# Optimization experiments

Measured on AMD Instinct MI355X. Metric: run time of the kernel, lower is better.

Reference implementation:

```python
"""Two-layer interleaved hybrid decoder trunk.

Layer 0: pre-RMSNorm -> stick-breaking attention (strictly causal, no positional
         encoding) -> residual; pre-RMSNorm -> causal depthwise-conv gated MLP -> residual.
Layer 1: pre-RMSNorm -> DSA-style sparse attention (lightning indexer, top-k key
         gather, QK-norm + rotary, causal) -> residual; pre-RMSNorm -> conv gated MLP -> residual.

Input  x: (BATCH, SEQ, D_MODEL) float32
Output  : (BATCH, SEQ, D_MODEL)
"""
import math
import jax, jax.numpy as jnp
from jax import lax

D_MODEL = 2048
BATCH = 4
SEQ = 2048
DEPTH = 2

N_MIXERS = 2
N_HEADS = 16
HEAD_DIM = D_MODEL // N_HEADS
DSA_KV_HEADS = 4
DSA_GROUP = N_HEADS // DSA_KV_HEADS
IDX_HEADS = 16
IDX_DIM = 128
TOPK_MAX = 256
Q_BLOCK = 128
D_FF = 5632
CONV_WIDTH = 3
ROPE_THETA = 10000.0
NORM_EPS = 1e-6
N_A_LAYERS = (DEPTH + 1) // 2
N_B_LAYERS = DEPTH // 2

DSA_Q_COLS = N_HEADS * HEAD_DIM
DSA_KV_COLS = DSA_KV_HEADS * HEAD_DIM
DSA_QI_COLS = IDX_HEADS * IDX_DIM
DSA_KI_COLS = IDX_DIM
DSA_WI_COLS = IDX_HEADS
DSA_IN_COLS = DSA_Q_COLS + 2 * DSA_KV_COLS + DSA_QI_COLS + DSA_KI_COLS + DSA_WI_COLS


def _rmsnorm(x, g):
    xf = x.astype(jnp.float32)
    y = xf * lax.rsqrt(jnp.mean(xf * xf, axis=-1, keepdims=True) + NORM_EPS)
    return (y * g.astype(jnp.float32)).astype(x.dtype)


def _rope_tables(seq_len, dim):
    inv_freq = 1.0 / (ROPE_THETA ** (jnp.arange(0, dim, 2, dtype=jnp.float32) / dim))
    ang = jnp.arange(seq_len, dtype=jnp.float32)[:, None] * inv_freq[None, :]
    return jnp.cos(ang), jnp.sin(ang)


def _rope(x, cos, sin):
    half = x.shape[-1] // 2
    shp = (x.shape[1],) + (1,) * (x.ndim - 3) + (half,)
    c = cos.reshape(shp).astype(x.dtype)
    s = sin.reshape(shp).astype(x.dtype)
    x1, x2 = x[..., :half], x[..., half:]
    return jnp.concatenate([x1 * c - x2 * s, x2 * c + x1 * s], axis=-1)


def _stick_breaking_attention(h, w_qkv, w_o):
    B, S, _ = h.shape
    qkv = (h @ w_qkv).reshape(B, S, 3, N_HEADS, HEAD_DIM)
    q = qkv[:, :, 0].transpose(0, 2, 1, 3)
    k = qkv[:, :, 1].transpose(0, 2, 1, 3)
    v = qkv[:, :, 2].transpose(0, 2, 1, 3)
    nb = S // Q_BLOCK
    q_blocks = q.reshape(B, N_HEADS, nb, Q_BLOCK, HEAD_DIM).transpose(2, 0, 1, 3, 4)
    s_pos = jnp.arange(S)
    scale = 1.0 / math.sqrt(HEAD_DIM)

    def one_block(args):
        qb, bi = args
        t_pos = bi * Q_BLOCK + jnp.arange(Q_BLOCK)
        z = jnp.einsum('bhtd,bhsd->bhts', qb, k).astype(jnp.float32) * scale
        mask = (s_pos[None, :] < t_pos[:, None])[None, None]
        neg_log_1m_beta = jnp.where(mask, jax.nn.softplus(z), 0.0)
        between = lax.cumsum(neg_log_1m_beta, axis=3, reverse=True) - neg_log_1m_beta
        log_a = jax.nn.log_sigmoid(z) - between
        a = jnp.where(mask, jnp.exp(log_a), 0.0)
        return jnp.einsum('bhts,bhsd->bhtd', a.astype(v.dtype), v)

    out = lax.map(one_block, (q_blocks, jnp.arange(nb)))
    out = out.transpose(1, 0, 3, 2, 4).reshape(B, S, N_HEADS * HEAD_DIM)
    return out @ w_o


def _dsa_attention(h, w_in, q_norm_g, k_norm_g, ik_norm_g, w_o):
    B, S, _ = h.shape
    proj = h @ w_in
    o0 = DSA_Q_COLS
    o1 = o0 + DSA_KV_COLS
    o2 = o1 + DSA_KV_COLS
    o3 = o2 + DSA_QI_COLS
    o4 = o3 + DSA_KI_COLS
    q = proj[..., :o0].reshape(B, S, N_HEADS, HEAD_DIM)
    k = proj[..., o0:o1].reshape(B, S, DSA_KV_HEADS, HEAD_DIM)
    v = proj[..., o1:o2].reshape(B, S, DSA_KV_HEADS, HEAD_DIM)
    qi = proj[..., o2:o3].reshape(B, S, IDX_HEADS, IDX_DIM)
    ki = proj[..., o3:o4]
    wi = proj[..., o4:]

    cos, sin = _rope_tables(S, HEAD_DIM)
    q = _rope(_rmsnorm(q, q_norm_g), cos, sin)
    k = _rope(_rmsnorm(k, k_norm_g), cos, sin)
    cos_i, sin_i = _rope_tables(S, IDX_DIM)
    qi = _rope(qi, cos_i, sin_i)
    ki = _rope(_rmsnorm(ki, ik_norm_g), cos_i, sin_i)

    topk = min(TOPK_MAX, S // 4)
    nb = S // Q_BLOCK
    q_b = q.reshape(B, nb, Q_BLOCK, N_HEADS, HEAD_DIM).swapaxes(0, 1)
    qi_b = qi.reshape(B, nb, Q_BLOCK, IDX_HEADS, IDX_DIM).swapaxes(0, 1)
    wi_b = wi.reshape(B, nb, Q_BLOCK, IDX_HEADS).swapaxes(0, 1)
    s_pos = jnp.arange(S)
    b_idx = jnp.arange(B)[:, None, None]
    idx_scale = 1.0 / math.sqrt(IDX_DIM)
    head_w_scale = 1.0 / math.sqrt(IDX_HEADS)
    attn_scale = 1.0 / math.sqrt(HEAD_DIM)

    def one_block(args):
        qb, qib, wib, bi = args
        t_pos = bi * Q_BLOCK + jnp.arange(Q_BLOCK)
        logits = jnp.einsum('bthe,bse->bths', qib, ki).astype(jnp.float32) * idx_scale
        score = jnp.einsum('bths,bth->bts', jax.nn.relu(logits),
                           wib.astype(jnp.float32)) * head_w_scale
        admissible = (s_pos[None, :] <= t_pos[:, None])[None]
        score = jnp.where(admissible, score, -jnp.inf)
        _, sel = lax.top_k(score, topk)
        k_sel = k[b_idx, sel]
        v_sel = v[b_idx, sel]
        valid = sel <= t_pos[None, :, None]
        qg = qb.reshape(B, Q_BLOCK, DSA_KV_HEADS, DSA_GROUP, HEAD_DIM)
        s = jnp.einsum('btgrd,btkgd->btgrk', qg, k_sel).astype(jnp.float32) * attn_scale
        s = jnp.where(valid[:, :, None, None, :], s, -jnp.inf)
        p = jax.nn.softmax(s, axis=-1)
        o = jnp.einsum('btgrk,btkgd->btgrd', p.astype(v.dtype), v_sel)
        return o.reshape(B, Q_BLOCK, N_HEADS * HEAD_DIM)

    out = lax.map(one_block, (q_b, qi_b, wi_b, jnp.arange(nb)))
    out = out.swapaxes(0, 1).reshape(B, S, N_HEADS * HEAD_DIM)
    return out @ w_o


def _conv_ffn(h, w_up, conv_w, conv_b, w_down):
    u = h @ w_up
    S = u.shape[1]
    up = jnp.pad(u, ((0, 0), (CONV_WIDTH - 1, 0), (0, 0)))
    c = conv_b
    for j in range(CONV_WIDTH):
        c = c + up[:, j:j + S] * conv_w[j]
    gate, val = jnp.split(c, 2, axis=-1)
    return (jax.nn.silu(gate) * val) @ w_down


def setup_inputs(seed: int = 0) -> dict:
    key = jax.random.key(seed)
    ks = jax.random.split(key, 16)
    f32 = jnp.float32

    def nrm(k, shape, fan_in):
        return jax.random.normal(k, shape, f32) * (fan_in ** -0.5)

    def gain(k, shape):
        return 1.0 + 0.02 * jax.random.normal(k, shape, f32)

    return {
        "x": jax.random.normal(ks[0], (BATCH, SEQ, D_MODEL), f32),
        "attn_norm_g": gain(ks[1], (DEPTH, D_MODEL)),
        "ffn_norm_g": gain(ks[2], (DEPTH, D_MODEL)),
        "sb_w_qkv": nrm(ks[3], (N_A_LAYERS, D_MODEL, 3 * N_HEADS * HEAD_DIM), D_MODEL),
        "sb_w_o": nrm(ks[4], (N_A_LAYERS, N_HEADS * HEAD_DIM, D_MODEL), N_HEADS * HEAD_DIM),
        "dsa_w_in": nrm(ks[5], (N_B_LAYERS, D_MODEL, DSA_IN_COLS), D_MODEL),
        "dsa_q_norm_g": gain(ks[6], (N_B_LAYERS, HEAD_DIM)),
        "dsa_k_norm_g": gain(ks[7], (N_B_LAYERS, HEAD_DIM)),
        "dsa_ik_norm_g": gain(ks[8], (N_B_LAYERS, IDX_DIM)),
        "dsa_w_o": nrm(ks[9], (N_B_LAYERS, N_HEADS * HEAD_DIM, D_MODEL), N_HEADS * HEAD_DIM),
        "ffn_w_up": nrm(ks[10], (DEPTH, D_MODEL, 2 * D_FF), D_MODEL),
        "ffn_conv_w": nrm(ks[11], (DEPTH, CONV_WIDTH, 2 * D_FF), CONV_WIDTH),
        "ffn_conv_b": 0.01 * jax.random.normal(ks[12], (DEPTH, 2 * D_FF), f32),
        "ffn_w_down": nrm(ks[13], (DEPTH, D_FF, D_MODEL), D_FF),
    }


def reference(x, attn_norm_g, ffn_norm_g, sb_w_qkv, sb_w_o, dsa_w_in, dsa_q_norm_g,
              dsa_k_norm_g, dsa_ik_norm_g, dsa_w_o, ffn_w_up, ffn_conv_w, ffn_conv_b,
              ffn_w_down):
    for i in range(DEPTH):
        h = _rmsnorm(x, attn_norm_g[i])
        j = i // N_MIXERS
        if i % N_MIXERS == 0:
            mix = _stick_breaking_attention(h, sb_w_qkv[j], sb_w_o[j])
        else:
            mix = _dsa_attention(h, dsa_w_in[j], dsa_q_norm_g[j], dsa_k_norm_g[j],
                                 dsa_ik_norm_g[j], dsa_w_o[j])
        x = x + mix
        h = _rmsnorm(x, ffn_norm_g[i])
        x = x + _conv_ffn(h, ffn_w_up[i], ffn_conv_w[i], ffn_conv_b[i], ffn_w_down[i])
    return x
```

## Files before the change

### kernel.hip

```cpp
#include <hip/hip_runtime.h>
#include <hip/hip_cooperative_groups.h>
#include <cstdio>
#include <cstdint>
namespace cg = cooperative_groups;

#ifndef MK_ONE_LAUNCH
#define MK_ONE_LAUNCH 1
#endif

#define LAS __attribute__((address_space(3)))
typedef unsigned short bf16_t;
typedef short bf16x8 __attribute__((ext_vector_type(8)));
typedef short s16x4 __attribute__((ext_vector_type(4)));
typedef float f32x4 __attribute__((ext_vector_type(4)));
typedef float f32x2 __attribute__((ext_vector_type(2)));
typedef float f32x16 __attribute__((ext_vector_type(16)));
typedef unsigned u32x4 __attribute__((ext_vector_type(4)));
typedef unsigned u32x2 __attribute__((ext_vector_type(2)));
typedef __bf16 bf16x2_t __attribute__((ext_vector_type(2)));

constexpr int BATCH = 4, SEQ = 2048, DM = 2048, NH = 16, HD = 128, MTOK = BATCH * SEQ;
constexpr int FF = 5632, NUP = 2 * FF, NQKV = 3 * DM;
constexpr int KVH = 4, NIN = 5264, NINP = 5376;
constexpr int TOPK = 256;
// ... 486 lines not shown
    else if (it < WI2) j = WJ{a.w_in, a.attn_g + DM, (bf16_t*)(ws + WS_WIN), DM, NIN, NINP, WM_IN, it - WI1};
    else if (it < WI3) j = WJ{a.w_o1, nullptr, (bf16_t*)(ws + WS_WO1), DM, DM, DM, WM_PLAIN, it - WI2};
    else if (it < WI4) j = WJ{a.w_up, a.ffn_g, (bf16_t*)(ws + WS_WUP), DM, NUP, NUP, WM_UP, it - WI3};
    else if (it < WI5) j = WJ{a.w_up + (size_t)DM * NUP, a.ffn_g + DM, (bf16_t*)(ws + WS_WUP + 44 * MiB), DM, NUP, NUP, WM_UP, it - WI4};
    else if (it < WI6) j = WJ{a.w_down, nullptr, (bf16_t*)(ws + WS_WDN), FF, DM, DM, WM_PLAIN, it - WI5};
    else               j = WJ{a.w_down + (size_t)FF * DM, nullptr, (bf16_t*)(ws + WS_WDN + 22 * MiB), FF, DM, DM, WM_PLAIN, it - WI6};
    return j;
}
__device__ __forceinline__ void prologue_phase(const Args& a, LAS unsigned char* lds, int gw, int ngw, int wave, int lane) {
    unsigned char* ws = a.ws;
    LAS float* scr = (LAS float*)(lds + wave * 16640);
    {
        int it = gw;
        if (it < WI7) {
            f32x4 va[16], vb[16];
            WJ ja = wj_decode(a, it), jb = ja;
            tr_load(ja, lane, va);
            for (;;) {
                int nx = it + ngw; bool hn = nx < WI7;
                if (hn) { jb = wj_decode(a, nx); tr_load(jb, lane, vb); }
                tr_process(ja, lane, va, scr);
                if (!hn) break;
                it = nx; nx = it + ngw; hn = nx < WI7;
                if (hn) { ja = wj_decode(a, nx); tr_load(ja, lane, va); }
                tr_process(jb, lane, vb, scr);
                if (!hn) break;
                it = nx;
            }
        }
    }
    bf16_t* XB = (bf16_t*)(ws + WS_XB);
    for (int m = gw; m < MTOK; m += ngw) {
        const f32x4* xr = (const f32x4*)(a.x + (size_t)m * DM) + lane;
        f32x4 v[8]; float s = 0.f;
#pragma unroll
        for (int j = 0; j < 8; ++j) { v[j] = xr[64 * j]; s += (v[j].x * v[j].x + v[j].y * v[j].y) + (v[j].z * v[j].z + v[j].w * v[j].w); }
        const float rstd = 1.0f / sqrtf(wave_sum(s) * (1.0f / DM) + NORM_EPS);
        u32x2* o8 = (u32x2*)(XB + (size_t)m * DM) + lane;
#pragma unroll
        for (int j = 0; j < 8; ++j) { const f32x4 g = ((const f32x4*)a.attn_g)[lane + 64 * j]; u32x2 w; w.x = pk2(v[j].x * rstd * g.x, v[j].y * rstd * g.y); w.y = pk2(v[j].z * rstd * g.z, v[j].w * rstd * g.w); o8[64 * j] = w; }
    }
    if (gw == 0) { float* gn = (float*)(ws + WS_GAIN); for (int i = lane; i < 128; i += 64) { gn[i] = a.qn_g[i]; gn[128 + i] = a.kn_g[i]; gn[256 + i] = a.ikn_g[i]; } }
    float* rc = (float*)(ws + WS_ROPE); float* rsn = rc + SEQ * 64;
    for (int i = gw * 64 + lane; i < SEQ * 64; i += ngw * 64) {
        const int pos = i >> 6, fi = i & 63;
        const float inv_freq = (float)(1.0 / exp2((double)fi * (2.0 / 128.0) * 13.287712379549449));
        const float ang = (float)pos * inv_freq;
        const double x = (double)ang; const double kq = rint(x * 0.63661977236758134308);
        double r = __builtin_fma(-kq, 1.57079632679489655800e+00, x); r = __builtin_fma(-kq, 6.12323399573676603587e-17, r);
        const double r2 = r * r;
        double sp = -1.0 / 6227020800.0; sp = sp * r2 + 1.0 / 39916800.0; sp = sp * r2 - 1.0 / 362880.0; sp = sp * r2 + 1.0 / 5040.0; sp = sp * r2 - 1.0 / 120.0; sp = sp * r2 + 1.0 / 6.0; const double sv = r - r * r2 * sp;
        double cp = 1.0 / 87178291200.0; cp = cp * r2 - 1.0 / 479001600.0; cp = cp * r2 + 1.0 / 3628800.0; cp = cp * r2 - 1.0 / 40320.0; cp = cp * r2 + 1.0 / 720.0; cp = cp * r2 - 1.0 / 24.0; cp = cp * r2 + 0.5; const double cv = 1.0 - r2 * cp;
        const int q = ((int)kq) & 3;
        const double cs = (q == 0) ? cv : (q == 1) ? -sv : (q == 2) ? -cv : sv;
        const double sn = (q == 0) ? sv : (q == 1) ? cv : (q == 2) ? -sv : -cv;
        rc[i] = (float)cs; rsn[i] = (float)sn;
    }
}

constexpr float SB_EXIT = 220.0f;
__device__ __forceinline__ void sb_attn_phase(const bf16_t* __restrict__ Q, const bf16_t* __restrict__ K, const bf16_t* __restrict__ Vt, bf16_t* __restrict__ O, int gw, int ngw, int lane) {
    const int r = lane & 31, hh = lane >> 5;
    bf16x8 uf[2];
#pragma unroll
    for (int s2 = 0; s2 < 2; ++s2) { u32x4 w;
        unsigned e[8];
#pragma unroll
        for (int j = 0; j < 8; ++j) { const int key = 16 * s2 + 8 * (j >> 2) + 4 * hh + (j & 3); e[j] = (key >= r) ? 0x3f80u : 0u; }
        w.x = e[0] | (e[1] << 16); w.y = e[2] | (e[3] << 16); w.z = e[4] | (e[5] << 16); w.w = e[6] | (e[7] << 16); uf[s2] = __builtin_bit_cast(bf16x8, w); }
    for (int unit = gw; unit < BATCH * NH * 64; unit += ngw) {
        const int bh = unit >> 6, qt = 63 - (unit & 63), b = bh >> 4, h = bh & 15, q0 = qt * 32;
        const bf16_t* qp = Q + (size_t)(b * SEQ + q0 + r) * DM + h * HD + 8 * hh;
        bf16x8 qf[8];
#pragma unroll
        for (int s = 0; s < 8; ++s) qf[s] = *(const bf16x8*)(qp + 16 * s);
        f32x16 o[4];
#pragma unroll
        for (int d = 0; d < 4; ++d) o[d] = f32x16{};
        float carry = 0.f;
        const bf16_t* kbase = K + (size_t)(b * SEQ + r) * DM + h * HD + 8 * hh;
        const bf16_t* vbase = Vt + ((size_t)bh * HD + r) * SEQ + 4 * hh;
        for (int kt = qt; kt >= 0; --kt) {
            const int key0 = kt * 32;
            const bf16_t* kp = kbase + (size_t)key0 * DM;
            bf16x8 kf[8];
#pragma unroll
            for (int s = 0; s < 8; ++s) kf[s] = *(const bf16x8*)(kp + 16 * s);
            bf16x8 vf[4][2];
#pragma unroll
            for (int d = 0; d < 4; ++d)
#pragma unroll
                for (int s2 = 0; s2 < 2; ++s2) { const bf16_t* vp = vbase + (size_t)(32 * d) * SEQ + key0 + 16 * s2;
                    const s16x4 lo = *(const s16x4*)vp, hi = *(const s16x4*)(vp + 8);
                    vf[d][s2] = (bf16x8){lo[0], lo[1], lo[2], lo[3], hi[0], hi[1], hi[2], hi[3]}; }
            f32x16 p = f32x16{};
#pragma unroll
            for (int s = 0; s < 8; ++s) p = __builtin_amdgcn_mfma_f32_32x32x16_bf16(kf[s], qf[s], p, 0, 0, 0);
            const bool diag = (kt == qt);
            f32x16 sp;
#pragma unroll
            for (int i = 0; i < 16; ++i) { const float z = p[i]; float v = fmaxf(z, 0.f) + __builtin_amdgcn_logf(1.0f + __builtin_amdgcn_exp2f(-fabsf(z)));
                if (diag && crow(i, hh) >= r) v = 0.f; sp[i] = v; }
            f32x16 c;
#pragma unroll
            for (int i = 0; i < 16; ++i) c[i] = carry;
            c = __builtin_amdgcn_mfma_f32_32x32x16_bf16(uf[0], pack8(sp, 0), c, 0, 0, 0);
            c = __builtin_amdgcn_mfma_f32_32x32x16_bf16(uf[1], pack8(sp, 8), c, 0, 0, 0);
            f32x16 av;
#pragma unroll
            for (int i = 0; i < 16; ++i) { float v = __builtin_amdgcn_exp2f(p[i] - c[i]); if (diag && crow(i, hh) >= r) v = 0.f; av[i] = v; }
            carry = swap_max(c[0]);
            const bf16x8 pa0 = pack8(av, 0), pa1 = pack8(av, 8);
#pragma unroll
            for (int d = 0; d < 4; ++d) { o[d] = __builtin_amdgcn_mfma_f32_32x32x16_bf16(vf[d][0], pa0, o[d], 0, 0, 0); o[d] = __builtin_amdgcn_mfma_f32_32x32x16_bf16(vf[d][1], pa1, o[d], 0, 0, 0); }
            if (__all(carry > SB_EXIT)) break;
        }
        bf16_t* op = O + (size_t)(b * SEQ + q0 + r) * DM + h * HD + 4 * hh;
#pragma unroll
        for (int d = 0; d < 4; ++d)
#pragma unroll
            for (int g = 0; g < 4; ++g) { u32x2 w; w.x = pk2(o[d][4 * g], o[d][4 * g + 1]); w.y = pk2(o[d][4 * g + 2], o[d][4 * g + 3]); *(u32x2*)(op + 32 * d + 8 * g) = w; }
    }
}

__device__ __forceinline__ void conv_phase(const bf16_t* __restrict__ U, const float* __restrict__ cw, const float* __restrict__ cb, bf16_t* __restrict__ ACT, int gtid, int nthreads) {
    constexpr int C8 = FF / 8;
    for (int it = gtid; it < MTOK * C8; it += nthreads) {
        const int row = it / C8, c8 = it - row * C8, j0 = c8 * 8, pn = j0 >> 7, q = j0 & 127, s = row & 2047;
        const bf16_t* ug = U + (size_t)row * NUP + 256 * pn + q;
        float cgv[2][8];
#pragma unroll
        for (int half = 0; half < 2; ++half) {
            const bf16_t* up = ug + half * 128; const int cc = half * FF + j0;
            const f32x4 b0 = *(const f32x4*)(cb + cc), b1 = *(const f32x4*)(cb + cc + 4);
            float accv[8] = {b0[0], b0[1], b0[2], b0[3], b1[0], b1[1], b1[2], b1[3]};
#pragma unroll
            for (int tap = 0; tap < 3; ++tap) { const int back = 2 - tap;
                if (s >= back) { const u32x4 w = *(const u32x4*)(up - (size_t)back * NUP);
                    const f32x4 w0 = *(const f32x4*)(cw + (size_t)tap * NUP + cc), w1 = *(const f32x4*)(cw + (size_t)tap * NUP + cc + 4);
                    accv[0] += __uint_as_float(w.x << 16) * w0[0]; accv[1] += __uint_as_float(w.x & 0xffff0000u) * w0[1];
                    accv[2] += __uint_as_float(w.y << 16) * w0[2]; accv[3] += __uint_as_float(w.y & 0xffff0000u) * w0[3];
                    accv[4] += __uint_as_float(w.z << 16) * w1[0]; accv[5] += __uint_as_float(w.z & 0xffff0000u) * w1[1];
                    accv[6] += __uint_as_float(w.w << 16) * w1[2]; accv[7] += __uint_as_float(w.w & 0xffff0000u) * w1[3]; } }
#pragma unroll
            for (int e = 0; e < 8; ++e) cgv[half][e] = accv[e];
        }
        float a8[8];
#pragma unroll
        for (int e = 0; e < 8; ++e) { const float gx = cgv[0][e]; a8[e] = gx / (1.0f + __expf(-gx)) * cgv[1][e]; }
        u32x4 w; w.x = pk2(a8[0], a8[1]); w.y = pk2(a8[2], a8[3]); w.z = pk2(a8[4], a8[5]); w.w = pk2(a8[6], a8[7]);
        *(u32x4*)(ACT + (size_t)row * FF + j0) = w;
    }
}

__device__ __forceinline__ unsigned fmap(float f) { const unsigned u = __float_as_uint(f); return (u & 0x80000000u) ? ~u : (u | 0x80000000u); }
__device__ __forceinline__ void indexer_unit(const bf16_t* __restrict__ QI, const bf16_t* __restrict__ KI, const float* __restrict__ WI, unsigned* __restrict__ MASK, LAS float* sc, int b, int t0, int wave, int lane) {
    const int r = lane & 31, hh = lane >> 5, ql_r = r >> 4, head_r = r & 15;
    const int tw = t0 + 2 * wave;
    const bf16_t* ap = QI + (size_t)(b * SEQ + tw + ql_r) * DM + head_r * HD + 8 * hh;
    bf16x8 af[8];
#pragma unroll
    for (int s = 0; s < 8; ++s) af[s] = *(const bf16x8*)(ap + 16 * s);
    float wv[16];
#pragma unroll
    for (int i = 0; i < 16; ++i) { const int rw = crow(i, hh); wv[i] = WI[(size_t)(b * SEQ + tw + (rw >> 4)) * 16 + (rw & 15)]; }
    const int nkt = (t0 + 16 + 31) >> 5;
    const bf16_t* kb = KI + (size_t)(b * SEQ + r) * HD + 8 * hh;
    LAS float* myrow = sc + (2 * wave + hh) * SEQ;
    const int tq = tw + hh;
    for (int kt = 0; kt < nkt; ++kt) {
        const bf16_t* kp = kb + (size_t)kt * 32 * HD;
        bf16x8 bfr[8];
#pragma unroll
        for (int s = 0; s < 8; ++s) bfr[s] = *(const bf16x8*)(kp + 16 * s);
        f32x16 c = f32x16{};
#pragma unroll
        for (int s = 0; s < 8; ++s) c = __builtin_amdgcn_mfma_f32_32x32x16_bf16(af[s], bfr[s], c, 0, 0, 0);
        float s0 = 0.f, s1 = 0.f;
#pragma unroll
        for (int i = 0; i < 8; ++i) { s0 += wv[i] * fmaxf(c[i], 0.f); s1 += wv[i + 8] * fmaxf(c[i + 8], 0.f); }
        const float t0s = swap_sum(s0), t1s = swap_sum(s1);
        const int key = kt * 32 + r;
        float v = (hh ? t1s : t0s) + 0.0f;
        if (key > tq) v = -INFINITY;
        myrow[key] = v;
    }
    asm volatile("s_waitcnt lgkmcnt(0)" ::: "memory");
    for (int ql = 0; ql < 2; ++ql) {
        const int t = tw + ql, n = t + 1;
        unsigned* mrow = MASK + (size_t)(b * SEQ + t) * 64;
        if (n <= TOPK) {
            const int key0 = 32 * lane; unsigned w;
            if (key0 + 31 <= t) w = 0xffffffffu; else if (key0 > t) w = 0u; else w = (1u << (t - key0 + 1)) - 1u;
            mrow[lane] = w;
        } else {
            const LAS float* row = sc + (2 * wave + ql) * SEQ;
            unsigned uv[32];
#pragma unroll
            for (int e = 0; e < 32; ++e) { const int key = e * 64 + lane; uv[e] = (key < n) ? fmap(row[key]) : 0x007fffffu; }
            unsigned prefix = 0u;
            for (int bit = 31; bit >= 0; --bit) {
                const unsigned cand = prefix | (1u << bit); int cnt = 0;
#pragma unroll
                for (int e = 0; e < 32; ++e) cnt += __popcll(__ballot(uv[e] >= cand));
                if (cnt >= TOPK) prefix = cand;
            }
            int cgt = 0;
#pragma unroll
            for (int e = 0; e < 32; ++e) cgt += __popcll(__ballot(uv[e] > prefix));
            const int need = TOPK - cgt; int running = 0;
            const unsigned long long ltm = (1ull << lane) - 1ull;
            unsigned long long keep = 0ull;
#pragma unroll
            for (int e = 0; e < 32; ++e) {
                const unsigned long long eq = __ballot(uv[e] == prefix);
                const bool sel = (uv[e] > prefix) || (uv[e] == prefix && (running + __popcll(eq & ltm)) < need);
                const unsigned long long m64 = __ballot(sel);
                running += __popcll(eq);
                if (lane == e) keep = m64;
            }
            if (lane < 32) *(unsigned long long*)(mrow + 2 * lane) = keep;
        }
    }
    asm volatile("s_waitcnt lgkmcnt(0)" ::: "memory");
}

__device__ __forceinline__ void dsa_attn_unit(const bf16_t* __restrict__ QD, const bf16_t* __restrict__ KD, const bf16_t* __restrict__ VTD, const unsigned* __restrict__ MASK, bf16_t* __restrict__ O,
                                              int b, int g, int h, int q0, int lane) {
    const int r = lane & 31, hh = lane >> 5;
    const bf16_t* qp = QD + (size_t)(b * SEQ + q0 + r) * DM + h * HD + 8 * hh;
    bf16x8 qf[8];
#pragma unroll
    for (int s = 0; s < 8; ++s) qf[s] = *(const bf16x8*)(qp + 16 * s);
    f32x16 o[4];
#pragma unroll
    for (int d = 0; d < 4; ++d) o[d] = f32x16{};
    float mrun = -1e30f, lrun = 0.f;
    const bf16_t* kbase = KD + (size_t)(b * SEQ + r) * (KVH * HD) + g * HD + 8 * hh;
    const bf16_t* vbase = VTD + ((size_t)(b * KVH + g) * HD + r) * SEQ + 4 * hh;
    const unsigned* mrow = MASK + (size_t)(b * SEQ + q0 + r) * 64;
    const int nkt = (q0 + 32) >> 5;
    for (int kt = 0; kt < nkt; ++kt) {
        const int key0 = kt * 32;
        const bf16_t* kp = kbase + (size_t)key0 * (KVH * HD);
        bf16x8 kf[8];
#pragma unroll
        for (int s = 0; s < 8; ++s) kf[s] = *(const bf16x8*)(kp + 16 * s);
        const unsigned mw = mrow[kt];
        bf16x8 vf[4][2];
#pragma unroll
        for (int d = 0; d < 4; ++d)
#pragma unroll
            for (int s2 = 0; s2 < 2; ++s2) { const bf16_t* vp = vbase + (size_t)(32 * d) * SEQ + key0 + 16 * s2;
                const s16x4 lo = *(const s16x4*)vp, hi = *(const s16x4*)(vp + 8);
                vf[d][s2] = (bf16x8){lo[0], lo[1], lo[2], lo[3], hi[0], hi[1], hi[2], hi[3]}; }
        f32x16 p = f32x16{};
#pragma unroll
        for (int s = 0; s < 8; ++s) p = __builtin_amdgcn_mfma_f32_32x32x16_bf16(kf[s], qf[s], p, 0, 0, 0);
        float tmax = -1e30f;
#pragma unroll
        for (int i = 0; i < 16; ++i) { const bool valid = (mw >> crow(i, hh)) & 1u; tmax = fmaxf(tmax, valid ? p[i] : -1e30f); }
        tmax = swap_max(tmax);
        const float mnew = fmaxf(mrun, tmax), alpha = __builtin_amdgcn_exp2f(mrun - mnew);
        float ls = 0.f; f32x16 pe;
#pragma unroll
        for (int i = 0; i < 16; ++i) { const bool valid = (mw >> crow(i, hh)) & 1u; const float e = valid ? __builtin_amdgcn_exp2f(p[i] - mnew) : 0.f; pe[i] = e; ls += e; }
        lrun = lrun * alpha + ls; mrun = mnew;
#pragma unroll
        for (int d = 0; d < 4; ++d)
#pragma unroll
            for (int i = 0; i < 16; ++i) o[d][i] *= alpha;
        const bf16x8 pa0 = pack8(pe, 0), pa1 = pack8(pe, 8);
#pragma unroll
        for (int d = 0; d < 4; ++d) { o[d] = __builtin_amdgcn_mfma_f32_32x32x16_bf16(vf[d][0], pa0, o[d], 0, 0, 0); o[d] = __builtin_amdgcn_mfma_f32_32x32x16_bf16(vf[d][1], pa1, o[d], 0, 0, 0); }
    }
    const float linv = 1.0f / swap_sum(lrun);
    bf16_t* op = O + (size_t)(b * SEQ + q0 + r) * DM + h * HD + 4 * hh;
#pragma unroll
    for (int d = 0; d < 4; ++d)
#pragma unroll
        for (int gq = 0; gq < 4; ++gq) { u32x2 w; w.x = pk2(o[d][4 * gq] * linv, o[d][4 * gq + 1] * linv); w.y = pk2(o[d][4 * gq + 2] * linv, o[d][4 * gq + 3] * linv); *(u32x2*)(op + 32 * d + 8 * gq) = w; }
}


constexpr int KSTR = 272, VSTR = 136, KTILE_B = 64 * KSTR, VTILE_B = 128 * VSTR, KVBUF_B = KTILE_B + VTILE_B;
struct KVStage {
    u32x4 k[2], v[2];
    __device__ __forceinline__ void load(const unsigned char* kg, size_t kstride, const unsigned char* vg, size_t vstride, int tid) {
#pragma unroll
        for (int i = 0; i < 2; ++i) { const int c = tid + 512 * i; k[i] = *(const u32x4*)(kg + (size_t)(c >> 4) * kstride + (c & 15) * 16); v[i] = *(const u32x4*)(vg + (size_t)(c >> 3) * vstride + (c & 7) * 16); }
    }
    __device__ __forceinline__ void store(LAS unsigned char* buf, int tid) const {
#pragma unroll
        for (int i = 0; i < 2; ++i) { const int c = tid + 512 * i;
            *(LAS u32x4*)(buf + (c >> 4) * KSTR + (c & 15) * 16) = k[i];
            LAS unsigned char* vp = buf + KTILE_B + (c >> 3) * VSTR + (c & 7) * 16;
            *(LAS u32x2*)vp = (u32x2){v[i].x, v[i].y}; *(LAS u32x2*)(vp + 8) = (u32x2){v[i].z, v[i].w}; }
    }
};

__device__ __forceinline__ void dsa_attn_block(const bf16_t* __restrict__ QD, const bf16_t* __restrict__ KD, const bf16_t* __restrict__ VTD, const unsigned* __restrict__ MASK, bf16_t* __restrict__ O,
                                               LAS unsigned char* lds, int b, int g, int qb64, int wave, int lane, int tid) {
    const int r = lane & 31, hh = lane >> 5, h = 4 * g + (wave & 3), q0 = 64 * qb64 + 32 * (wave >> 2);
    const bf16_t* qp = QD + (size_t)(b * SEQ + q0 + r) * DM + h * HD + 8 * hh;
    bf16x8 qf[8];
#pragma unroll
    for (int s = 0; s < 8; ++s) qf[s] = *(const bf16x8*)(qp + 16 * s);
    f32x16 o[4];
#pragma unroll
    for (int d = 0; d < 4; ++d) o[d] = f32x16{};
    float mrun = -1e30f, lrun = 0.f;
    const unsigned char* kg = (const unsigned char*)(KD + (size_t)(b * SEQ) * (KVH * HD) + g * HD);
    const unsigned char* vg = (const unsigned char*)(VTD + (size_t)(b * KVH + g) * HD * SEQ);
    const unsigned long long* mrow = (const unsigned long long*)(MASK + (size_t)(b * SEQ + q0 + r) * 64);
    KVStage st;
    st.load(kg, KVH * HD * 2, vg, SEQ * 2, tid);
    st.store(lds, tid);
    asm volatile("s_waitcnt lgkmcnt(0)" ::: "memory"); __builtin_amdgcn_s_barrier(); asm volatile("" ::: "memory");
    for (int kt = 0; kt <= qb64; ++kt) {
        LAS unsigned char* buf = lds + (kt & 1) * KVBUF_B;
        const bool hn = kt < qb64;
        if (hn) st.load(kg + (size_t)(kt + 1) * 64 * (KVH * HD * 2), KVH * HD * 2, vg + (size_t)(kt + 1) * 64 * 2, SEQ * 2, tid);
        const unsigned long long mw = mrow[kt];
        const bool two = (64 * kt + 32) <= q0 + 31;
        f32x16 p0 = f32x16{}, p1 = f32x16{};
        { const LAS unsigned char* kp = buf + r * KSTR + 16 * hh;
#pragma unroll
            for (int s = 0; s < 8; ++s) p0 = __builtin_amdgcn_mfma_f32_32x32x16_bf16(*(const LAS bf16x8*)(kp + 32 * s), qf[s], p0, 0, 0, 0);
            if (two) {
#pragma unroll
                for (int s = 0; s < 8; ++s) p1 = __builtin_amdgcn_mfma_f32_32x32x16_bf16(*(const LAS bf16x8*)(kp + 32 * KSTR + 32 * s), qf[s], p1, 0, 0, 0); } }
        const unsigned m0 = ((unsigned)mw) >> (4 * hh), m1 = two ? (((unsigned)(mw >> 32)) >> (4 * hh)) : 0u;
        float tmax = -1e30f;
#pragma unroll
        for (int i = 0; i < 16; ++i) { const int kb = crow(i, 0); tmax = fmaxf(tmax, ((m0 >> kb) & 1u) ? p0[i] : -1e30f); tmax = fmaxf(tmax, ((m1 >> kb) & 1u) ? p1[i] : -1e30f); }
        tmax = swap_max(tmax);
        const float mnew = fmaxf(mrun, tmax), alpha = __builtin_amdgcn_exp2f(mrun - mnew);
        float ls = 0.f;
#pragma unroll
        for (int i = 0; i < 16; ++i) { const int kb = crow(i, 0);
            const float e0 = ((m0 >> kb) & 1u) ? __builtin_amdgcn_exp2f(p0[i] - mnew) : 0.f, e1 = ((m1 >> kb) & 1u) ? __builtin_amdgcn_exp2f(p1[i] - mnew) : 0.f;
            p0[i] = e0; p1[i] = e1; ls += e0 + e1; }
        lrun = lrun * alpha + ls; mrun = mnew;
#pragma unroll
        for (int d = 0; d < 4; ++d)
#pragma unroll
            for (int i = 0; i < 16; ++i) o[d][i] *= alpha;
        const bf16x8 pa0 = pack8(p0, 0), pa1 = pack8(p0, 8), pa2 = pack8(p1, 0), pa3 = pack8(p1, 8);
        const LAS unsigned char* vb = buf + KTILE_B + r * VSTR + 8 * hh;
#pragma unroll
        for (int d = 0; d < 4; ++d) {
            const LAS unsigned char* vp = vb + 32 * d * VSTR;
#define VFRAG(ks) ({ const s16x4 lo_ = *(const LAS s16x4*)(vp + 32 * (ks)), hi_ = *(const LAS s16x4*)(vp + 32 * (ks) + 16); (bf16x8){lo_[0], lo_[1], lo_[2], lo_[3], hi_[0], hi_[1], hi_[2], hi_[3]}; })
            o[d] = __builtin_amdgcn_mfma_f32_32x32x16_bf16(VFRAG(0), pa0, o[d], 0, 0, 0);
            o[d] = __builtin_amdgcn_mfma_f32_32x32x16_bf16(VFRAG(1), pa1, o[d], 0, 0, 0);
            if (two) { o[d] = __builtin_amdgcn_mfma_f32_32x32x16_bf16(VFRAG(2), pa2, o[d], 0, 0, 0);
                       o[d] = __builtin_amdgcn_mfma_f32_32x32x16_bf16(VFRAG(3), pa3, o[d], 0, 0, 0); }
#undef VFRAG
        }
        if (hn) st.store(lds + ((kt + 1) & 1) * KVBUF_B, tid);
        asm volatile("s_waitcnt lgkmcnt(0)" ::: "memory"); __builtin_amdgcn_s_barrier(); asm volatile("" ::: "memory");
    }
    const float linv = 1.0f / swap_sum(lrun);
    bf16_t* op = O + (size_t)(b * SEQ + q0 + r) * DM + h * HD + 4 * hh;
#pragma unroll
    for (int d = 0; d < 4; ++d)
#pragma unroll
        for (int gq = 0; gq < 4; ++gq) { u32x2 w; w.x = pk2(o[d][4 * gq] * linv, o[d][4 * gq + 1] * linv); w.y = pk2(o[d][4 * gq + 2] * linv, o[d][4 * gq + 3] * linv); *(u32x2*)(op + 32 * d + 8 * gq) = w; }
}

constexpr int N_PHASES = 12;
__global__ void __launch_bounds__(512, 2) fwd_kernel(Args a) {
    extern __shared__ __attribute__((aligned(16))) unsigned char lds_raw[];
    LAS unsigned char* lds = (LAS unsigned char*)lds_raw;
    cg::grid_group grid = cg::this_grid();
    const int tid = threadIdx.x, lane = tid & 63, wave = __builtin_amdgcn_readfirstlane(tid >> 6);
    const int G = gridDim.x, bx = blockIdx.x;
    const int gw = bx * 8 + wave, ngw = G * 8;
    unsigned char* ws = a.ws;
    const int lo = a.ph_lo, hi = a.ph_hi;
#ifndef REP_PHASE
#define REP_PHASE -1
#endif
#ifndef REP_COUNT
#define REP_COUNT 1
#endif
#define IN(k) (lo <= (k) && (k) < hi)
#define GSYNC(k) do { if ((k) == 0) grid.sync(); else xcd_barrier(xbar); } while (0)
#define SEAM(k) do { if (IN(k) && IN((k) + 1)) GSYNC(k); } while (0)
#define REPS(k) for (int rep_ = 0; rep_ < ((k) == REP_PHASE ? REP_COUNT : 1); ++rep_, (void)(((k) == REP_PHASE && rep_ < REP_COUNT) ? (xcd_barrier(xbar), 0) : 0))
    bf16_t* XB = (bf16_t*)(ws + WS_XB); float* X1 = (float*)(ws + WS_X1); float* X2 = (float*)(ws + WS_X2); float* PART = (float*)(ws + WS_PART);
    bf16_t* Qb = (bf16_t*)(ws + WS_Q); bf16_t* Kb = (bf16_t*)(ws + WS_K); bf16_t* Vtb = (bf16_t*)(ws + WS_VT); bf16_t* Ob = (bf16_t*)(ws + WS_O);
    bf16_t* QIb = (bf16_t*)(ws + WS_QI); bf16_t* KDb = (bf16_t*)(ws + WS_KD); bf16_t* VTDb = (bf16_t*)(ws + WS_VTD); bf16_t* KIb = (bf16_t*)(ws + WS_KI);
    float* WIb = (float*)(ws + WS_WI); unsigned* MASKb = (unsigned*)(ws + WS_MASK);
    bf16_t* ACTb = (bf16_t*)(ws + WS_ACT);
    const float* ropeC = (const float*)(ws + WS_ROPE); const float* ropeS = ropeC + SEQ * 64;

    if (tid < 16) ((volatile LAS unsigned*)(lds + LDS_MISC))[tid] = 0u;
    __syncthreads();
    XcdBarrier xbar = xcd_barrier_post((unsigned*)(ws + WS_CTL), (volatile LAS unsigned*)(lds + LDS_MISC) + 8);
    if (IN(0)) REPS(0) { prologue_phase(a, lds, gw, ngw, wave, lane); }
    SEAM(0);
    if (IN(1)) REPS(1) {
        pg8::Gemm g{XB, (const bf16_t*)(ws + WS_WQKV), MTOK, NQKV, DM}; pg8::StaticOrder S; S.init(MTOK, NQKV, G, bx);
        EpiQKV E{ws};
        pg8::gemm_phase<EpiQKV, pg8::StaticOrder, true, true>(lds, g, S, E);
    }
    SEAM(1);
    if (IN(2)) REPS(2) { sb_attn_phase(Qb, Kb, Vtb, Ob, gw, ngw, lane); }
    SEAM(2);
    if (IN(3)) REPS(3) {
        pg8::Gemm g{Ob, (const bf16_t*)(ws + WS_WO0), MTOK, DM, DM}; pg8::StaticOrder S; S.init(MTOK, DM, G, bx);
        EpiRes E{a.x, X1, XB, PART};
        pg8::gemm_phase<EpiRes, pg8::StaticOrder, true, true>(lds, g, S, E);
    }
    SEAM(3);
    if (IN(4)) REPS(4) {
        pg8::Gemm g{XB, (const bf16_t*)(ws + WS_WUP), MTOK, NUP, DM, 254, -2}; pg8::StaticOrder S; S.init_tiles(33, NUP / 256, G, bx);
        EpiUpConv E{ACTb, PART, a.conv_w, a.conv_b, (LAS float*)(lds + LDS_EPI)};
        pg8::gemm_phase<EpiUpConv, pg8::StaticOrder, true, true>(lds, g, S, E);
    }
    SEAM(4);
    if (IN(5)) REPS(5) {
        pg8::Gemm g{ACTb, (const bf16_t*)(ws + WS_WDN), MTOK, DM, FF}; pg8::StaticOrder S; S.init(MTOK, DM, G, bx);
        EpiRes E{X1, X2, XB, PART};
        pg8::gemm_phase<EpiRes, pg8::StaticOrder, true, true>(lds, g, S, E);
    }
    SEAM(5);
    if (IN(6)) REPS(6) {
        pg8::Gemm g{XB, (const bf16_t*)(ws + WS_WIN), MTOK, NINP, DM}; pg8::StaticOrder S; S.init(MTOK, NINP, G, bx);
        EpiDsaIn E{ws, (LAS float*)(lds + LDS_EPI)};
        pg8::gemm_phase<EpiDsaIn, pg8::StaticOrder, true, true>(lds, g, S, E);
    }
    SEAM(6);
    if (IN(7)) REPS(7) {
        for (int pr = bx; pr < 256; pr += G) { const int b = pr >> 6, p = pr & 63;
            indexer_unit(QIb, KIb, WIb, MASKb, (LAS float*)lds, b, 16 * (127 - p), wave, lane);
            indexer_unit(QIb, KIb, WIb, MASKb, (LAS float*)lds, b, 16 * p, wave, lane); }
    }
    SEAM(7);
    if (IN(8)) REPS(8) {
        for (int pr = bx; pr < 256; pr += G) { const int b = pr >> 6, g = (pr >> 4) & 3, p = pr & 15;
            for (int half = 0; half < 2; ++half) dsa_attn_block(Qb, KDb, VTDb, MASKb, Ob, lds, b, g, half ? p : 31 - p, wave, lane, tid); }
    }
    SEAM(8);
    if (IN(9)) REPS(9) {
        pg8::Gemm g{Ob, (const bf16_t*)(ws + WS_WO1), MTOK, DM, DM}; pg8::StaticOrder S; S.init(MTOK, DM, G, bx);
        EpiRes E{X2, X1, XB, PART};
        pg8::gemm_phase<EpiRes, pg8::StaticOrder, true, true>(lds, g, S, E);
    }
    SEAM(9);
    if (IN(10)) REPS(10) {
        pg8::Gemm g{XB, (const bf16_t*)(ws + WS_WUP + 44 * MiB), MTOK, NUP, DM, 254, -2}; pg8::StaticOrder S; S.init_tiles(33, NUP / 256, G, bx);
        EpiUpConv E{ACTb, PART, a.conv_w + 3 * NUP, a.conv_b + NUP, (LAS float*)(lds + LDS_EPI)};
        pg8::gemm_phase<EpiUpConv, pg8::StaticOrder, true, true>(lds, g, S, E);
    }
    SEAM(10);
    if (IN(11)) REPS(11) {
        pg8::Gemm g{ACTb, (const bf16_t*)(ws + WS_WDN + 22 * MiB), MTOK, DM, FF}; pg8::StaticOrder S; S.init(MTOK, DM, G, bx);
        EpiRes E{X1, a.out, nullptr, nullptr};
        pg8::gemm_phase<EpiRes, pg8::StaticOrder, true, true>(lds, g, S, E);
    }
#undef IN
#undef SEAM
}

extern "C" void kernel_launch(void* const* d_in, const int* in_sizes, int n_in, void* d_out, int out_size, void* d_ws, size_t ws_size, hipStream_t stream) {
    static int grid = 0;
    if (grid == 0) {
        if (n_in != 14 || out_size != MTOK * DM || ws_size < WS_END) { fprintf(stderr, "kernel_launch: unexpected shapes (n_in %d out %d ws %zu)\n", n_in, out_size, ws_size); grid = -1; return; }
        int dev = 0, cus = 0, per_cu = 0;
        hipGetDevice(&dev); hipDeviceGetAttribute(&cus, hipDeviceAttributeMultiprocessorCount, dev);
        if (hipFuncSetAttribute((const void*)fwd_kernel, hipFuncAttributeMaxDynamicSharedMemorySize, LDS_BYTES) != hipSuccess) { fprintf(stderr, "kernel_launch: hipFuncSetAttribute failed\n"); grid = -1; return; }
        if (hipOccupancyMaxActiveBlocksPerMultiprocessor(&per_cu, (const void*)fwd_kernel, 512, LDS_BYTES) != hipSuccess || per_cu < 1) { fprintf(stderr, "kernel_launch: occupancy query says %d\n", per_cu); per_cu = 1; }
        (void)hipGetLastError();
        grid = cus;
    }
    if (grid < 0) return;
    Args a{};
    a.x = (const float*)d_in[0]; a.attn_g = (const float*)d_in[1]; a.ffn_g = (const float*)d_in[2]; a.w_qkv = (const float*)d_in[3]; a.w_o0 = (const float*)d_in[4]; a.w_in = (const float*)d_in[5];
    a.qn_g = (const float*)d_in[6]; a.kn_g = (const float*)d_in[7]; a.ikn_g = (const float*)d_in[8]; a.w_o1 = (const float*)d_in[9]; a.w_up = (const float*)d_in[10]; a.conv_w = (const float*)d_in[11];
    a.conv_b = (const float*)d_in[12]; a.w_down = (const float*)d_in[13]; a.out = (float*)d_out; a.ws = (unsigned char*)d_ws;
    if (hipMemsetAsync((char*)d_ws + WS_CTL, 0, CTL_BYTES, stream) != hipSuccess) { fprintf(stderr, "kernel_launch: hipMemsetAsync failed\n"); return; }
#if MK_ONE_LAUNCH
    a.ph_lo = 0; a.ph_hi = N_PHASES;
    void* args[] = {&a};
    hipError_t e = hipLaunchCooperativeKernel((const void*)fwd_kernel, dim3(grid), dim3(512), args, LDS_BYTES, stream);
    if (e != hipSuccess) fprintf(stderr, "cooperative launch failed: %s (grid %d)\n", hipGetErrorString(e), grid);
#else
    for (int p = 0; p < N_PHASES; ++p) {
        a.ph_lo = p; a.ph_hi = p + 1;
        void* args[] = {&a};
        hipError_t e = hipLaunchCooperativeKernel((const void*)fwd_kernel, dim3(grid), dim3(512), args, LDS_BYTES, stream);
        if (e != hipSuccess) { fprintf(stderr, "launch %d failed: %s (grid %d)\n", p, hipGetErrorString(e), grid); break; }
    }
#endif
}
```

Baseline: 2.227 ms.

## Rework attention and indexer phases with LDS-staged tiles and deeper prefetch

The DSA attention block now stages Q in LDS instead of holding it in registers, and prefetches K/V two tiles ahead through two alternating register stages. The stick-breaking attention phase is replaced by a block-cooperative version: K/V tiles are shared through LDS and walked from the diagonal backward, MFMA computes the cumulative carry, and the block exits early once every wave's carry is saturated. The indexer is rewritten to stage index keys through LDS, write raw scores to a scratch buffer (reusing the activation region), then pick the top-k per row with a radix bit search and emit mask rows. These changes aim to cut register pressure, hide global load latency and reduce redundant loads, at the cost of more LDS use and a scratch buffer that must not overlap live data.

Measured after the change: 2.055 ms. 1.08x faster.

```diff
diff --git a/kernel.hip b/kernel.hip
--- a/kernel.hip
+++ b/kernel.hip
@@ -812,10 +812,15 @@
 __device__ __forceinline__ void dsa_attn_block(const bf16_t* __restrict__ QD, const bf16_t* __restrict__ KD, const bf16_t* __restrict__ VTD, const unsigned* __restrict__ MASK, bf16_t* __restrict__ O,
                                                LAS unsigned char* lds, int b, int g, int qb64, int wave, int lane, int tid) {
     const int r = lane & 31, hh = lane >> 5, h = 4 * g + (wave & 3), q0 = 64 * qb64 + 32 * (wave >> 2);
-    const bf16_t* qp = QD + (size_t)(b * SEQ + q0 + r) * DM + h * HD + 8 * hh;
-    bf16x8 qf[8];
-#pragma unroll
-    for (int s = 0; s < 8; ++s) qf[s] = *(const bf16x8*)(qp + 16 * s);
+    LAS unsigned char* qlds = lds + 2 * KVBUF_B + wave * (32 * KSTR);
+    { const unsigned char* qg = (const unsigned char*)(QD + (size_t)(b * SEQ + q0) * DM + h * HD);
+        u32x4 t[8];
+#pragma unroll
+        for (int i = 0; i < 8; ++i) { const int c = lane + 64 * i; t[i] = *(const u32x4*)(qg + (size_t)(c >> 4) * (DM * 2) + (c & 15) * 16); }
+#pragma unroll
+        for (int i = 0; i < 8; ++i) { const int c = lane + 64 * i; *(LAS u32x4*)(qlds + (c >> 4) * KSTR + (c & 15) * 16) = t[i]; }
+        asm volatile("s_waitcnt lgkmcnt(0)" ::: "memory"); }
+    const LAS unsigned char* qfp = qlds + r * KSTR + 16 * hh;
     f32x16 o[4];
 #pragma unroll
     for (int d = 0; d < 4; ++d) o[d] = f32x16{};
@@ -823,18 +828,22 @@
     const unsigned char* kg = (const unsigned char*)(KD + (size_t)(b * SEQ) * (KVH * HD) + g * HD);
     const unsigned char* vg = (const unsigned char*)(VTD + (size_t)(b * KVH + g) * HD * SEQ);
     const unsigned long long* mrow = (const unsigned long long*)(MASK + (size_t)(b * SEQ + q0 + r) * 64);
-    KVStage st;
-    st.load(kg, KVH * HD * 2, vg, SEQ * 2, tid);
-    st.store(lds, tid);
+    KVStage sA, sB;
+#define MA_LOAD(ST, t) ST.load(kg + (size_t)(t) * 64 * (KVH * HD * 2), KVH * HD * 2, vg + (size_t)(t) * 64 * 2, SEQ * 2, tid)
+    MA_LOAD(sA, 0);
+    sA.store(lds, tid);
     asm volatile("s_waitcnt lgkmcnt(0)" ::: "memory"); __builtin_amdgcn_s_barrier(); asm volatile("" ::: "memory");
+    if (qb64 >= 1) MA_LOAD(sA, 1);
+    if (qb64 >= 2) MA_LOAD(sB, 2);
     for (int kt = 0; kt <= qb64; ++kt) {
         LAS unsigned char* buf = lds + (kt & 1) * KVBUF_B;
-        const bool hn = kt < qb64;
-        if (hn) st.load(kg + (size_t)(kt + 1) * 64 * (KVH * HD * 2), KVH * HD * 2, vg + (size_t)(kt + 1) * 64 * 2, SEQ * 2, tid);
         const unsigned long long mw = mrow[kt];
         const bool two = (64 * kt + 32) <= q0 + 31;
         f32x16 p0 = f32x16{}, p1 = f32x16{};
         { const LAS unsigned char* kp = buf + r * KSTR + 16 * hh;
+            bf16x8 qf[8];
+#pragma unroll
+            for (int s = 0; s < 8; ++s) qf[s] = *(const LAS bf16x8*)(qfp + 32 * s);
 #pragma unroll
             for (int s = 0; s < 8; ++s) p0 = __builtin_amdgcn_mfma_f32_32x32x16_bf16(*(const LAS bf16x8*)(kp + 32 * s), qf[s], p0, 0, 0, 0);
             if (two) {
@@ -868,15 +877,210 @@
                        o[d] = __builtin_amdgcn_mfma_f32_32x32x16_bf16(VFRAG(3), pa3, o[d], 0, 0, 0); }
 #undef VFRAG
         }
-        if (hn) st.store(lds + ((kt + 1) & 1) * KVBUF_B, tid);
+        if (kt & 1) { if (kt + 1 <= qb64) sB.store(lds + ((kt + 1) & 1) * KVBUF_B, tid); if (kt + 3 <= qb64) MA_LOAD(sB, kt + 3); }
+        else        { if (kt + 1 <= qb64) sA.store(lds + ((kt + 1) & 1) * KVBUF_B, tid); if (kt + 3 <= qb64) MA_LOAD(sA, kt + 3); }
         asm volatile("s_waitcnt lgkmcnt(0)" ::: "memory"); __builtin_amdgcn_s_barrier(); asm volatile("" ::: "memory");
     }
+#undef MA_LOAD
+    asm volatile("s_waitcnt vmcnt(0)" ::: "memory");
     const float linv = 1.0f / swap_sum(lrun);
     bf16_t* op = O + (size_t)(b * SEQ + q0 + r) * DM + h * HD + 4 * hh;
 #pragma unroll
     for (int d = 0; d < 4; ++d)
 #pragma unroll
         for (int gq = 0; gq < 4; ++gq) { u32x2 w; w.x = pk2(o[d][4 * gq] * linv, o[d][4 * gq + 1] * linv); w.y = pk2(o[d][4 * gq + 2] * linv, o[d][4 * gq + 3] * linv); *(u32x2*)(op + 32 * d + 8 * gq) = w; }
+}
+
+
+__device__ __forceinline__ void sb_subtile(const LAS unsigned char* kp, const LAS unsigned char* vb, const bf16x8 (&qf)[8], const bf16x8 (&uf)[2], f32x16 (&o)[4], float& carry, bool diag, int rm) {
+    f32x16 p = f32x16{};
+#pragma unroll
+    for (int s = 0; s < 8; ++s) p = __builtin_amdgcn_mfma_f32_32x32x16_bf16(*(const LAS bf16x8*)(kp + 32 * s), qf[s], p, 0, 0, 0);
+    f32x16 sp;
+#pragma unroll
+    for (int i = 0; i < 16; ++i) { const float z = p[i]; float v = fmaxf(z, 0.f) + __builtin_amdgcn_logf(1.0f + __builtin_amdgcn_exp2f(-fabsf(z)));
+        if (diag && crow(i, 0) >= rm) v = 0.f; sp[i] = v; }
+    f32x16 c;
+#pragma unroll
+    for (int i = 0; i < 16; ++i) c[i] = carry;
+    c = __builtin_amdgcn_mfma_f32_32x32x16_bf16(uf[0], pack8(sp, 0), c, 0, 0, 0);
+    c = __builtin_amdgcn_mfma_f32_32x32x16_bf16(uf[1], pack8(sp, 8), c, 0, 0, 0);
+#pragma unroll
+    for (int i = 0; i < 16; ++i) { float v = __builtin_amdgcn_exp2f(p[i] - c[i]); if (diag && crow(i, 0) >= rm) v = 0.f; p[i] = v; }
+    carry = swap_max(c[0]);
+    const bf16x8 pa0 = pack8(p, 0), pa1 = pack8(p, 8);
+#pragma unroll
+    for (int d = 0; d < 4; ++d) { const LAS unsigned char* vp = vb + 32 * d * VSTR;
+        const s16x4 l0 = *(const LAS s16x4*)vp, h0 = *(const LAS s16x4*)(vp + 16), l1 = *(const LAS s16x4*)(vp + 32), h1 = *(const LAS s16x4*)(vp + 48);
+        o[d] = __builtin_amdgcn_mfma_f32_32x32x16_bf16((bf16x8){l0[0], l0[1], l0[2], l0[3], h0[0], h0[1], h0[2], h0[3]}, pa0, o[d], 0, 0, 0);
+        o[d] = __builtin_amdgcn_mfma_f32_32x32x16_bf16((bf16x8){l1[0], l1[1], l1[2], l1[3], h1[0], h1[1], h1[2], h1[3]}, pa1, o[d], 0, 0, 0); }
+}
+__device__ __forceinline__ void sb_attn_block(const bf16_t* __restrict__ Q, const bf16_t* __restrict__ K, const bf16_t* __restrict__ Vt, bf16_t* __restrict__ O, LAS unsigned char* lds,
+                                              int bh, int qblk, int wave, int lane, int tid) {
+    const int r = lane & 31, hh = lane >> 5, b = bh >> 4, h = bh & 15, q0 = qblk * 256 + wave * 32, rm = r - 4 * hh;
+    bf16x8 uf[2];
+#pragma unroll
+    for (int s2 = 0; s2 < 2; ++s2) { u32x4 w; unsigned e[8];
+#pragma unroll
+        for (int j = 0; j < 8; ++j) { const int key = 16 * s2 + 8 * (j >> 2) + 4 * hh + (j & 3); e[j] = (key >= r) ? 0x3f80u : 0u; }
+        w.x = e[0] | (e[1] << 16); w.y = e[2] | (e[3] << 16); w.z = e[4] | (e[5] << 16); w.w = e[6] | (e[7] << 16); uf[s2] = __builtin_bit_cast(bf16x8, w); }
+    const bf16_t* qp = Q + (size_t)(b * SEQ + q0 + r) * DM + h * HD + 8 * hh;
+    bf16x8 qf[8];
+#pragma unroll
+    for (int s = 0; s < 8; ++s) qf[s] = *(const bf16x8*)(qp + 16 * s);
+    f32x16 o[4];
+#pragma unroll
+    for (int d = 0; d < 4; ++d) o[d] = f32x16{};
+    float carry = 0.f; bool done = false;
+    const unsigned char* kg = (const unsigned char*)(K + (size_t)(b * SEQ) * DM + h * HD);
+    const unsigned char* vg = (const unsigned char*)(Vt + (size_t)bh * HD * SEQ);
+    volatile LAS unsigned* flags = (volatile LAS unsigned*)(lds + 2 * KVBUF_B);
+    const int ktop = qblk * 4 + 3;
+    KVStage sA, sB;
+#define SB_LOAD(ST, t) ST.load(kg + (size_t)(t) * 64 * (DM * 2), DM * 2, vg + (size_t)(t) * 64 * 2, SEQ * 2, tid)
+    SB_LOAD(sA, ktop);
+    sA.store(lds, tid);
+    asm volatile("s_waitcnt lgkmcnt(0)" ::: "memory"); __builtin_amdgcn_s_barrier(); asm volatile("" ::: "memory");
+    if (ktop >= 1) SB_LOAD(sA, ktop - 1);
+    if (ktop >= 2) SB_LOAD(sB, ktop - 2);
+    int kt = ktop, it = 0; bool fin = false;
+#define SB_STEP(ST) do { \
+        const LAS unsigned char* buf = lds + (it & 1) * KVBUF_B; \
+        if (!done) { \
+            _Pragma("unroll") for (int j = 1; j >= 0; --j) { const int key0 = 64 * kt + 32 * j; \
+                if (!done && key0 <= q0) { \
+                    sb_subtile(buf + (32 * j + r) * KSTR + 16 * hh, buf + KTILE_B + r * VSTR + 64 * j + 8 * hh, qf, uf, o, carry, key0 == q0, rm); \
+                    if (__all(carry > SB_EXIT)) done = true; } } } \
+        if (kt >= 1) ST.store(lds + ((it + 1) & 1) * KVBUF_B, tid); \
+        if (kt >= 3) SB_LOAD(ST, kt - 3); \
+        if (lane == 0) flags[wave] = done ? 1u : 0u; \
+        asm volatile("s_waitcnt lgkmcnt(0)" ::: "memory"); __builtin_amdgcn_s_barrier(); asm volatile("" ::: "memory"); \
+        if (kt == 0) fin = true; \
+        else { unsigned nd = 0; _Pragma("unroll") for (int w = 0; w < 8; ++w) nd += flags[w]; if (nd == 8u) fin = true; } \
+        --kt; ++it; } while (0)
+    for (;;) { SB_STEP(sA); if (fin) break; SB_STEP(sB); if (fin) break; }
+#undef SB_STEP
+#undef SB_LOAD
+    asm volatile("s_waitcnt vmcnt(0)" ::: "memory");
+    bf16_t* op = O + (size_t)(b * SEQ + q0 + r) * DM + h * HD + 4 * hh;
+#pragma unroll
+    for (int d = 0; d < 4; ++d)
+#pragma unroll
+        for (int g = 0; g < 4; ++g) { u32x2 w; w.x = pk2(o[d][4 * g], o[d][4 * g + 1]); w.y = pk2(o[d][4 * g + 2], o[d][4 * g + 3]); *(u32x2*)(op + 32 * d + 8 * g) = w; }
+}
+
+
+__device__ __forceinline__ unsigned wave_total_u32(unsigned v) {
+    v += (unsigned)__builtin_amdgcn_update_dpp(0, (int)v, 0x111, 0xf, 0xf, true);
+    v += (unsigned)__builtin_amdgcn_update_dpp(0, (int)v, 0x112, 0xf, 0xf, true);
+    v += (unsigned)__builtin_amdgcn_update_dpp(0, (int)v, 0x114, 0xf, 0xf, true);
+    v += (unsigned)__builtin_amdgcn_update_dpp(0, (int)v, 0x118, 0xf, 0xf, true);
+    v += (unsigned)__builtin_amdgcn_update_dpp(0, (int)v, 0x142, 0xa, 0xf, false);
+    v += (unsigned)__builtin_amdgcn_update_dpp(0, (int)v, 0x143, 0xc, 0xf, false);
+    return (unsigned)__builtin_amdgcn_readlane((int)v, 63);
+}
+__device__ __forceinline__ void causal_mask_row(unsigned* mrow, int t, int lane) {
+    const int key0 = 32 * lane; unsigned w;
+    if (key0 + 31 <= t) w = 0xffffffffu; else if (key0 > t) w = 0u; else w = (1u << (t - key0 + 1)) - 1u;
+    mrow[lane] = w;
+}
+__device__ __forceinline__ void write_topk_mask(const unsigned (&uv)[32], unsigned prefix, unsigned* mrow, int lane) {
+    int cgt = 0;
+#pragma unroll
+    for (int e = 0; e < 32; ++e) cgt += __popcll(__ballot(uv[e] > prefix));
+    const int need = TOPK - cgt; int running = 0;
+    const unsigned long long ltm = (1ull << lane) - 1ull;
+    unsigned long long keep = 0ull;
+#pragma unroll
+    for (int e = 0; e < 32; ++e) {
+        const unsigned long long eq = __ballot(uv[e] == prefix);
+        const bool sel = (uv[e] > prefix) || (uv[e] == prefix && (running + __popcll(eq & ltm)) < need);
+        const unsigned long long m64 = __ballot(sel);
+        running += __popcll(eq);
+        if (lane == e) keep = m64;
+    }
+    if (lane < 32) *(unsigned long long*)(mrow + 2 * lane) = keep;
+}
+__device__ __forceinline__ void select_two(const float* rowa, const float* rowb, int ta, unsigned* mrowa, unsigned* mrowb, int lane) {
+    const int tb = ta + 1, na = ta + 1, nb = tb + 1;
+    if (nb <= TOPK) { causal_mask_row(mrowa, ta, lane); causal_mask_row(mrowb, tb, lane); return; }
+    float fa[32], fb[32];
+#pragma unroll
+    for (int e = 0; e < 32; ++e) { fa[e] = __builtin_nontemporal_load(rowa + e * 64 + lane); fb[e] = __builtin_nontemporal_load(rowb + e * 64 + lane); }
+    unsigned ua[32], ub[32];
+#pragma unroll
+    for (int e = 0; e < 32; ++e) { const int key = e * 64 + lane; const unsigned ma = fmap(fa[e]), mb = fmap(fb[e]); ua[e] = (key < na) ? ma : 0x007fffffu; ub[e] = (key < nb) ? mb : 0x007fffffu; }
+    unsigned pa = 0u, pb = 0u; bool da = false, db = false;
+    for (int bit = 31; bit >= 0; --bit) {
+        const unsigned ca = pa | (1u << bit), cb = pb | (1u << bit);
+        unsigned na_ = 0u, nb_ = 0u;
+#pragma unroll
+        for (int e = 0; e < 32; ++e) { na_ += (ua[e] >= ca) ? 1u : 0u; nb_ += (ub[e] >= cb) ? 1u : 0u; }
+        const unsigned tota = wave_total_u32(na_), totb = wave_total_u32(nb_);
+        if (!da && tota >= (unsigned)TOPK) { pa = ca; if (tota == (unsigned)TOPK) da = true; }
+        if (!db && totb >= (unsigned)TOPK) { pb = cb; if (totb == (unsigned)TOPK) db = true; }
+        if (da && db) break;
+    }
+    if (na <= TOPK) causal_mask_row(mrowa, ta, lane); else write_topk_mask(ua, pa, mrowa, lane);
+    write_topk_mask(ub, pb, mrowb, lane);
+}
+
+struct KiStage {
+    u32x4 k[4];
+    __device__ __forceinline__ void load(const unsigned char* kg, int tid) {
+#pragma unroll
+        for (int i = 0; i < 4; ++i) { const int c = tid + 512 * i; k[i] = *(const u32x4*)(kg + (size_t)(c >> 4) * (HD * 2) + (c & 15) * 16); }
+    }
+    __device__ __forceinline__ void store(LAS unsigned char* buf, int tid) const {
+#pragma unroll
+        for (int i = 0; i < 4; ++i) { const int c = tid + 512 * i; *(LAS u32x4*)(buf + (c >> 4) * KSTR + (c & 15) * 16) = k[i]; }
+    }
+};
+constexpr int KIBUF_B = 128 * KSTR;
+__device__ __forceinline__ void indexer_block(const bf16_t* __restrict__ QI, const bf16_t* __restrict__ KI, const float* __restrict__ WI, unsigned* __restrict__ MASK, float* __restrict__ SC,
+                                              LAS unsigned char* lds, int b, int qb16, int wave, int lane, int tid) {
+    const int r = lane & 31, hh = lane >> 5, t0 = 16 * qb16, tw = t0 + 2 * wave;
+    const bf16_t* ap = QI + (size_t)(b * SEQ + tw + (r >> 4)) * DM + (r & 15) * HD + 8 * hh;
+    bf16x8 af[8];
+#pragma unroll
+    for (int s = 0; s < 8; ++s) af[s] = *(const bf16x8*)(ap + 16 * s);
+    float wv[16];
+#pragma unroll
+    for (int i = 0; i < 16; ++i) { const int rw = crow(i, hh); wv[i] = WI[(size_t)(b * SEQ + tw + (rw >> 4)) * 16 + (rw & 15)]; }
+    float* myrow = SC + ((size_t)(b * 128 + qb16) * 16 + 2 * wave + hh) * SEQ;
+    const int tq = tw + hh, ntile = (t0 + 16 + 127) >> 7;
+    const unsigned char* kg = (const unsigned char*)(KI + (size_t)(b * SEQ) * HD);
+    KiStage sA, sB;
+    sA.load(kg, tid);
+    sA.store(lds, tid);
+    asm volatile("s_waitcnt lgkmcnt(0)" ::: "memory"); __builtin_amdgcn_s_barrier(); asm volatile("" ::: "memory");
+    if (ntile > 1) sA.load(kg + (size_t)1 * 128 * (HD * 2), tid);
+    if (ntile > 2) sB.load(kg + (size_t)2 * 128 * (HD * 2), tid);
+    for (int kt = 0; kt < ntile; ++kt) {
+        const LAS unsigned char* buf = lds + (kt & 1) * KIBUF_B;
+#pragma unroll
+        for (int j = 0; j < 4; ++j) { const int key0 = 128 * kt + 32 * j;
+            if (key0 <= t0 + 15) {
+                const LAS unsigned char* kp = buf + (32 * j + r) * KSTR + 16 * hh;
+                f32x16 c = f32x16{};
+#pragma unroll
+                for (int s = 0; s < 8; ++s) c = __builtin_amdgcn_mfma_f32_32x32x16_bf16(af[s], *(const LAS bf16x8*)(kp + 32 * s), c, 0, 0, 0);
+                float s0 = 0.f, s1 = 0.f;
+#pragma unroll
+                for (int i = 0; i < 8; ++i) { s0 += wv[i] * fmaxf(c[i], 0.f); s1 += wv[i + 8] * fmaxf(c[i + 8], 0.f); }
+                const float t0s = swap_sum(s0), t1s = swap_sum(s1);
+                const int key = key0 + r;
+                float v = (hh ? t1s : t0s) + 0.0f;
+                if (key > tq) v = -INFINITY;
+                myrow[key] = v; } }
+        if (kt & 1) { if (kt + 1 < ntile) sB.store(lds + ((kt + 1) & 1) * KIBUF_B, tid); if (kt + 3 < ntile) sB.load(kg + (size_t)(kt + 3) * 128 * (HD * 2), tid); }
+        else        { if (kt + 1 < ntile) sA.store(lds + ((kt + 1) & 1) * KIBUF_B, tid); if (kt + 3 < ntile) sA.load(kg + (size_t)(kt + 3) * 128 * (HD * 2), tid); }
+        asm volatile("s_waitcnt lgkmcnt(0)" ::: "memory"); __builtin_amdgcn_s_barrier(); asm volatile("" ::: "memory");
+    }
+    asm volatile("s_waitcnt vmcnt(0)" ::: "memory");
+    { const float* rowa = SC + ((size_t)(b * 128 + qb16) * 16 + 2 * wave) * SEQ;
+      unsigned* mrowa = MASK + (size_t)(b * SEQ + tw) * 64;
+      select_two(rowa, rowa + SEQ, tw, mrowa, mrowa + 64, lane); }
 }
 
 constexpr int N_PHASES = 12;
@@ -917,7 +1121,7 @@
         pg8::gemm_phase<EpiQKV, pg8::StaticOrder, true, true>(lds, g, S, E);
     }
     SEAM(1);
-    if (IN(2)) REPS(2) { sb_attn_phase(Qb, Kb, Vtb, Ob, gw, ngw, lane); }
+    if (IN(2)) REPS(2) { for (int unit = bx; unit < BATCH * NH * 8; unit += G) sb_attn_block(Qb, Kb, Vtb, Ob, lds, unit >> 3, 7 - (unit & 7), wave, lane, tid); }
     SEAM(2);
     if (IN(3)) REPS(3) {
         pg8::Gemm g{Ob, (const bf16_t*)(ws + WS_WO0), MTOK, DM, DM}; pg8::StaticOrder S; S.init(MTOK, DM, G, bx);
@@ -945,8 +1149,7 @@
     SEAM(6);
     if (IN(7)) REPS(7) {
         for (int pr = bx; pr < 256; pr += G) { const int b = pr >> 6, p = pr & 63;
-            indexer_unit(QIb, KIb, WIb, MASKb, (LAS float*)lds, b, 16 * (127 - p), wave, lane);
-            indexer_unit(QIb, KIb, WIb, MASKb, (LAS float*)lds, b, 16 * p, wave, lane); }
+            for (int half = 0; half < 2; ++half) indexer_block(QIb, KIb, WIb, MASKb, (float*)(ws + WS_ACT), lds, b, half ? p : 127 - p, wave, lane, tid); }
     }
     SEAM(7);
     if (IN(8)) REPS(8) {
```
